# Optimization experiments

Measured on AMD Instinct MI355X. Metric: run time of the kernel, lower is better.

## Reference

```python
"""Two-layer hybrid decoder trunk with parallel head groups (Hymba-style).

Each layer: h <- h + W_out( concat[ DiffAttn(u) * silu(z_A), FoXAttn(u) * silu(z_B) ] ),
with u = RMSNorm(h) and every branch input (q/k/v, gates, forget logits) taken from ONE
combined input projection u @ W_in. 16 learned meta tokens are prepended before layer 0
and dropped at the end; a final RMSNorm is applied.

Inputs:  x (BATCH, SEQ, D_MODEL) float32 plus per-layer parameters stacked on a leading DEPTH axis.
Output:  (BATCH, SEQ, D_MODEL).
"""
import math
import jax, jax.numpy as jnp
from jax import lax
import numpy as np


D_MODEL = 1024
BATCH = 2
SEQ = 8192
DEPTH = 2

N_META = 16
MIX_WIDTH = D_MODEL
DIFF_WIDTH = MIX_WIDTH // 2
FOX_WIDTH = MIX_WIDTH - DIFF_WIDTH
DIFF_QK_DIM = 64
DIFF_V_DIM = 2 * DIFF_QK_DIM
DIFF_HEADS = DIFF_WIDTH // DIFF_V_DIM
FOX_HEAD_DIM = 64
FOX_HEADS = FOX_WIDTH // FOX_HEAD_DIM
ROPE_THETA = 10000.0
Q_BLOCK = 128
NORM_EPS = 1e-6
SPLITS = (DIFF_HEADS * 2 * DIFF_QK_DIM, DIFF_HEADS * 2 * DIFF_QK_DIM, DIFF_WIDTH, DIFF_WIDTH,
          FOX_WIDTH, FOX_WIDTH, FOX_WIDTH, FOX_WIDTH, FOX_HEADS)
PROJ_WIDTH = sum(SPLITS)


def rms_norm(x, g):
    xf = x.astype(jnp.float32)
    y = xf * lax.rsqrt(jnp.mean(xf * xf, axis=-1, keepdims=True) + NORM_EPS)
    return (y * g.astype(jnp.float32)).astype(x.dtype)


def rope(t, pos):
    half = t.shape[-1] // 2
    inv = ROPE_THETA ** (-jnp.arange(half, dtype=jnp.float32) / half)
    ang = pos.astype(jnp.float32)[:, None] * inv[None, :]
    cos, sin = jnp.cos(ang), jnp.sin(ang)
    tf = t.astype(jnp.float32)
    t1, t2 = tf[..., :half], tf[..., half:]
    return jnp.concatenate([t1 * cos - t2 * sin, t2 * cos + t1 * sin], axis=-1).astype(t.dtype)


def sweep_query_blocks(block_fn, q_parts, pos):
    meta_out = block_fn(tuple(q[:, :, :N_META] for q in q_parts), pos[:N_META])

    def to_blocks(q):
        b, h, _, d = q.shape
        return jnp.moveaxis(q[:, :, N_META:].reshape(b, h, -1, Q_BLOCK, d), 2, 0)

    blocks = tuple(to_blocks(q) for q in q_parts)
    pos_blocks = pos[N_META:].reshape(-1, Q_BLOCK)
    outs = lax.map(lambda a: block_fn(a[0], a[1]), (blocks, pos_blocks))
    nb, b, h, t, dv = outs.shape
    real = jnp.moveaxis(outs, 0, 2).reshape(b, h, nb * t, dv)
    return jnp.concatenate([meta_out, real], axis=2)


def hybrid_layer(h, pos, norm_g, w_in, b_forget, lam_q1, lam_k1, lam_q2, lam_k2,
                 subln_g, w_out, lambda_init):
    bsz, length, _ = h.shape
    u = rms_norm(h, norm_g)
    proj = jnp.einsum('bld,dp->blp', u, w_in)
    split_points = np.cumsum(SPLITS)[:-1].tolist()
    dq, dk, dv, dz, fq, fk, fv, fz, f_logit = jnp.split(proj, split_points, axis=-1)

    def diff_qk(t):
        t = t.reshape(bsz, length, DIFF_HEADS, 2, DIFF_QK_DIM).transpose(3, 0, 2, 1, 4)
        return rope(t[0], pos), rope(t[1], pos)

    q1, q2 = diff_qk(dq)
    k1, k2 = diff_qk(dk)
    v_a = dv.reshape(bsz, length, DIFF_HEADS, DIFF_V_DIM).transpose(0, 2, 1, 3)
    lam = (jnp.exp(jnp.sum(lam_q1.astype(jnp.float32) * lam_k1.astype(jnp.float32)))
           - jnp.exp(jnp.sum(lam_q2.astype(jnp.float32) * lam_k2.astype(jnp.float32)))
           + lambda_init)
    d_scale = DIFF_QK_DIM ** -0.5

    def diff_block(qs, qpos):
        qa, qc = qs
        mask = pos[None, :] <= qpos[:, None]

        def probs(q, k):
            s = jnp.einsum('bhqd,bhkd->bhqk', q, k).astype(jnp.float32) * d_scale
            return jax.nn.softmax(jnp.where(mask, s, -jnp.inf), axis=-1)

        p = probs(qa, k1) - lam * probs(qc, k2)
        return jnp.einsum('bhqk,bhkd->bhqd', p.astype(v_a.dtype), v_a)

    o_a = sweep_query_blocks(diff_block, (q1, q2), pos)
    o_a = rms_norm(o_a, subln_g.reshape(DIFF_HEADS, 1, DIFF_V_DIM)) * (1.0 - lambda_init)
    o_a = o_a.transpose(0, 2, 1, 3).reshape(bsz, length, DIFF_WIDTH)

    def fox_heads(t):
        return t.reshape(bsz, length, FOX_HEADS, FOX_HEAD_DIM).transpose(0, 2, 1, 3)

    q_f, k_f, v_f = fox_heads(fq), fox_heads(fk), fox_heads(fv)
    log_f = jax.nn.log_sigmoid(f_logit.astype(jnp.float32) + b_forget.astype(jnp.float32))
    cum = jnp.cumsum(log_f, axis=1).transpose(0, 2, 1)
    f_scale = FOX_HEAD_DIM ** -0.5

    def fox_block(qs, qpos):
        q, c_q = qs
        mask = pos[None, :] <= qpos[:, None]
        s = (jnp.einsum('bhqd,bhkd->bhqk', q, k_f).astype(jnp.float32) * f_scale
             + c_q - cum[:, :, None, :])
        p = jax.nn.softmax(jnp.where(mask, s, -jnp.inf), axis=-1)
        return jnp.einsum('bhqk,bhkd->bhqd', p.astype(v_f.dtype), v_f)

    o_b = sweep_query_blocks(fox_block, (q_f, cum[..., None]), pos)
    o_b = o_b.transpose(0, 2, 1, 3).reshape(bsz, length, FOX_WIDTH)

    mixed = jnp.concatenate([o_a * jax.nn.silu(dz), o_b * jax.nn.silu(fz)], axis=-1)
    return h + jnp.einsum('blm,md->bld', mixed, w_out)


def setup_inputs(seed: int = 0) -> dict:
    key = jax.random.key(seed)
    ks = jax.random.split(key, 14)
    f32 = jnp.float32
    x = jax.random.normal(ks[0], (BATCH, SEQ, D_MODEL), f32)
    meta_tokens = jax.random.normal(ks[1], (N_META, D_MODEL), f32)
    norm_g = 1.0 + 0.02 * jax.random.normal(ks[2], (DEPTH, D_MODEL), f32)
    w_in = jax.random.normal(ks[3], (DEPTH, D_MODEL, PROJ_WIDTH), f32) * D_MODEL ** -0.5
    b_forget = (jnp.linspace(1.0, 6.0, FOX_HEADS, dtype=f32)[None, :]
                + 0.1 * jax.random.normal(ks[4], (DEPTH, FOX_HEADS), f32))
    lam_q1 = 0.1 * jax.random.normal(ks[5], (DEPTH, DIFF_QK_DIM), f32)
    lam_k1 = 0.1 * jax.random.normal(ks[6], (DEPTH, DIFF_QK_DIM), f32)
    lam_q2 = 0.1 * jax.random.normal(ks[7], (DEPTH, DIFF_QK_DIM), f32)
    lam_k2 = 0.1 * jax.random.normal(ks[8], (DEPTH, DIFF_QK_DIM), f32)
    subln_g = 1.0 + 0.02 * jax.random.normal(ks[9], (DEPTH, DIFF_WIDTH), f32)
    w_out = jax.random.normal(ks[10], (DEPTH, MIX_WIDTH, D_MODEL), f32) * MIX_WIDTH ** -0.5
    final_g = 1.0 + 0.02 * jax.random.normal(ks[11], (D_MODEL,), f32)
    return {'x': x, 'meta_tokens': meta_tokens, 'norm_g': norm_g, 'w_in': w_in,
            'b_forget': b_forget, 'lam_q1': lam_q1, 'lam_k1': lam_k1, 'lam_q2': lam_q2,
            'lam_k2': lam_k2, 'subln_g': subln_g, 'w_out': w_out, 'final_g': final_g}


def reference(x, meta_tokens, norm_g, w_in, b_forget, lam_q1, lam_k1, lam_q2, lam_k2,
              subln_g, w_out, final_g):
    bsz, _, dm = x.shape
    meta = jnp.broadcast_to(meta_tokens.astype(x.dtype)[None], (bsz, N_META, dm))
    h = jnp.concatenate([meta, x], axis=1)
    pos = jnp.arange(h.shape[1], dtype=jnp.int32)
    for layer in range(DEPTH):
        lambda_init = 0.8 - 0.6 * math.exp(-0.3 * layer)
        h = hybrid_layer(h, pos, norm_g[layer], w_in[layer], b_forget[layer],
                         lam_q1[layer], lam_k1[layer], lam_q2[layer], lam_k2[layer],
                         subln_g[layer], w_out[layer], lambda_init)
    return rms_norm(h, final_g)[:, N_META:]
```

## Files before the change

kernel.hip:

```cpp
#include <hip/hip_runtime.h>
#include <hip/hip_cooperative_groups.h>
#include <cstdio>
#include <cstdint>
#include <cmath>
namespace cg = cooperative_groups;

#ifndef MK_SINGLE
#define MK_SINGLE 1
#endif

constexpr int MG = 16384;
constexpr int NB = 2, T = 8192, NMETA = 16, LP = 8256, MV = 2 * LP  , MR = 16640, DM = 1024, NP = 4096, PW = 4104, TPB = LP / 64  , NT64 = MV / 64  ;
constexpr float LOG2E = 1.4426950408889634f;
constexpr float C2 = 0.125f * LOG2E;
constexpr float NORM_EPS = 1e-6f;

__device__ __forceinline__ bool row_valid(int R) { if (R >= MV) return false; const int pp = R >= LP ? R - LP : R; return pp >= 48; }
__device__ __forceinline__ int row_pos(int R) { const int pp = R >= LP ? R - LP : R; return pp - 48; }
__device__ __forceinline__ float* hrow(float* out, float* hside, int R) {
    if (R >= MV) return hside + (size_t)(128 + R - MV) * DM;
    const int b = R >= LP ? 1 : 0, pp = R - b * LP;
    if (pp < 64) return hside + (size_t)(b * 64 + pp) * DM;
    return out + ((size_t)b * T + (pp - 64)) * DM;
}
// ... 320 lines not shown
constexpr size_t WS_END = 223 * MiB;
static_assert(WS_HB + (size_t)MR * DM * 2 <= WS_MIX && WS_MIX + (size_t)MR * DM * 2 <= WS_P && WS_P + (size_t)MR * NP * 2 <= WS_END, "ws map");
constexpr int N_DIFF_UNITS = 8 * 65, N_FOX_UNITS = 16 * 33, N_UNITS = N_DIFF_UNITS + N_FOX_UNITS;

constexpr int LDS_BYTES = 147456;
constexpr int LDS_PREF = 132 * 1024, LDS_MISC = 133 * 1024;

struct Frame {
    const float *x, *meta, *norm_g, *w_in, *b_forget, *lq1, *lk1, *lq2, *lk2, *subln_g, *w_out, *final_g;
    float* out; unsigned char* ws;
    unsigned* ctl; float* lam; int* units; float* sumsq; float* cumtot; float* cumloc; float* hside; float* rope;
    bf16 *win_t, *wout_t, *hb, *mix, *P, *mixm;
    ldsp lds; int tid, lane, wave, G, bid;
};

__device__ __forceinline__ unsigned f2bf(float f) { unsigned u = __float_as_uint(f); return (u + 0x7fffu + ((u >> 16) & 1u)) >> 16; }
__device__ __forceinline__ unsigned pk2(float lo, float hi) { return f2bf(lo) | (f2bf(hi) << 16); }
__device__ __forceinline__ void transpose_item(const float* W, int ldw, bool ropemap, const float* g, bf16* WT, int nN, LAS float* scr, int item, int lane) {
    const int nblk = nN / 32, kb = item / nblk, nb = item % nblk, k0 = 64 * kb, n0 = 32 * nb;
    const int n = n0 + (lane & 31);
    int col = n; if (ropemap && n < 1024) { const int p = n & 63; col = (n & ~63) + (p >> 1) + 32 * (p & 1); }
    float wv_[32];
#pragma unroll
    for (int i = 0; i < 32; ++i) { const int kk = 2 * i + (lane >> 5); wv_[i] = W[(size_t)(k0 + kk) * ldw + col]; }
#pragma unroll
    for (int i = 0; i < 32; ++i) { const int kk = 2 * i + (lane >> 5); const float gv = g ? g[k0 + kk] : 1.f; scr[kk * 33 + (lane & 31)] = wv_[i] * gv; }
    asm volatile("s_waitcnt lgkmcnt(0)" ::: "memory");
    const int c = lane & 7;
#pragma unroll
    for (int j = 0; j < 4; ++j) { const int nn = (lane >> 3) + 8 * j; const LAS float* s = scr + (8 * c) * 33 + nn;
        u32x4 o; o.x = pk2(s[0 * 33], s[1 * 33]); o.y = pk2(s[2 * 33], s[3 * 33]); o.z = pk2(s[4 * 33], s[5 * 33]); o.w = pk2(s[6 * 33], s[7 * 33]);
        *(u32x4*)(WT + (size_t)(n0 + nn) * DM + k0 + 8 * c) = o; }
    asm volatile("s_waitcnt lgkmcnt(0)" ::: "memory");
}
__device__ __forceinline__ int unit_cost(int u, const float* bfg) {
    if (u < N_DIFF_UNITS) { const int qi = u % 65; return (qi == 0 ? 1 : 1 + 2 * qi) * 4; }
    const int v = u - N_DIFF_UNITS, qi = v % 33, h = (v / 33) & 7;
    const float rate = 1.44f * 1.65f * log1pf(expf(-bfg[h]));
    const int wt = 6 + (int)(95.0f / (64.0f * rate));
    const int full = (qi == 0 ? 1 : 1 + 4 * qi);
    return (full < wt ? full : wt) * 3;
}
__device__ __forceinline__ void p0_prologue(Frame& F) {
    const int gw = F.bid * 8 + F.wave, NGW = F.G * 8, gt = F.bid * 512 + F.tid, NGT = F.G * 512;
    LAS float* scr = (LAS float*)(F.lds + F.wave * 16384);
    constexpr int I_IN = 16 * (NP / 32), I_OUT = 16 * (DM / 32);
    for (int it = gw; it < 2 * (I_IN + I_OUT); it += NGW) {
        int r = it; const int l = r / (I_IN + I_OUT); r -= l * (I_IN + I_OUT);
        if (r < I_IN) transpose_item(F.w_in + (size_t)l * DM * PW, PW, true, F.norm_g + l * DM, F.win_t + (size_t)l * NP * DM, NP, scr, r, F.lane);
        else transpose_item(F.w_out + (size_t)l * DM * DM, DM, false, nullptr, F.wout_t + (size_t)l * DM * DM, DM, scr, r - I_IN, F.lane);
    }
    for (int m0 = gw * 4; m0 < MG; m0 += NGW * 4) {
        f32x4 v[4][4];
#pragma unroll
        for (int q = 0; q < 4; ++q)
#pragma unroll
            for (int j = 0; j < 4; ++j) v[q][j] = *(const f32x4*)(F.x + (size_t)(m0 + q) * DM + 4 * F.lane + 256 * j);
#pragma unroll
        for (int q = 0; q < 4; ++q) {
            const int m = m0 + q; float ss = 0.f;
#pragma unroll
            for (int j = 0; j < 4; ++j) {
                u32x2 w; w.x = pk2(v[q][j][0], v[q][j][1]); w.y = pk2(v[q][j][2], v[q][j][3]);
                *(u32x2*)(F.hb + (size_t)m * DM + 4 * F.lane + 256 * j) = w;
                ss += (v[q][j][0] * v[q][j][0] + v[q][j][1] * v[q][j][1]) + (v[q][j][2] * v[q][j][2] + v[q][j][3] * v[q][j][3]);
            }
            ss = wave_sum(ss);
            if (F.lane == 0) { F.sumsq[m] = ss; F.sumsq[MG + m] = 0.f; F.sumsq[2 * MG + m] = 0.f; }
        }
    }
    for (int i = gt; i < NMETA * DM; i += NGT) F.hside[i] = F.meta[i];
    for (int i = gt; i < 2 * 48 * (NP / 8); i += NGT) { const int rr = i / (NP / 8), c8 = i % (NP / 8); const int R = (rr / 48) * LP + (rr % 48);
        *(u32x4*)(F.P + (size_t)R * NP + c8 * 8) = (u32x4){0u, 0u, 0u, 0u}; }
    for (int i = gt; i < 8208 * 32; i += NGT) {
        const int pos = i >> 5, j = i & 31;
        const double inv = exp2(-(double)j * (13.287712379549449 / 32.0));
        const double ang = (double)pos * inv;
        double s, c; sincos(ang, &s, &c);
        F.rope[2 * i] = (float)c; F.rope[2 * i + 1] = (float)s;
    }
    if (F.bid == 0) {
        F.ctl[F.tid] = 0u;
        if (F.tid < 2) {
            const int l = F.tid; float s1 = 0.f, s2 = 0.f;
            for (int i = 0; i < 64; ++i) { s1 += F.lq1[l * 64 + i] * F.lk1[l * 64 + i]; s2 += F.lq2[l * 64 + i] * F.lk2[l * 64 + i]; }
            const float li = 0.8f - 0.6f * expf(-0.3f * (float)l);
            F.lam[l] = expf(s1) - expf(s2) + li;
        }
    }
    for (int ul = gw; ul < 2 * N_UNITS; ul += NGW) {
        const int l = ul / N_UNITS, u = ul - l * N_UNITS; const float* bfg = F.b_forget + l * 8;
        const int cu = unit_cost(u, bfg); int cnt = 0;
        for (int v = F.lane; v < N_UNITS; v += 64) { const int cv = unit_cost(v, bfg); cnt += (cv > cu || (cv == cu && v < u)) ? 1 : 0; }
#pragma unroll
        for (int o = 1; o < 64; o <<= 1) cnt += __shfl_xor(cnt, o);
        if (F.lane == 0) F.units[l * N_UNITS + cnt] = u;
    }
}

__device__ __forceinline__ void forget_item(Frame& F, int layer, int tile) {
    const float* W = F.w_in + (size_t)layer * DM * PW + 4096; const float* g = F.norm_g + layer * DM; const float* bfg = F.b_forget + layer * 8;
    ldsp wl = F.lds;
    LAS float* lf = (LAS float*)(F.lds + 40960);
#pragma unroll
    for (int q = 0; q < 2; ++q) { const int kk = F.tid + 512 * q; const float gv = g[kk];
        const f32x4 a = *(const f32x4*)(W + (size_t)kk * PW) * gv, b = *(const f32x4*)(W + (size_t)kk * PW + 4) * gv;
        *(LAS f32x4*)(wl + (kk >> 2) * 144 + (kk & 3) * 32) = a; *(LAS f32x4*)(wl + (kk >> 2) * 144 + (kk & 3) * 32 + 16) = b; }
    __syncthreads();
    const int row_l = F.tid >> 3, kp = F.tid & 7;
    const int fb = tile >> 7, fj = tile & 127; const size_t R0 = (size_t)fb * LP + 64 + 64 * fj;
    const float* xp = (layer == 0 ? F.x : (const float*)F.out) + ((size_t)tile * 64 + row_l) * DM;
    float acc[8] = {0.f, 0.f, 0.f, 0.f, 0.f, 0.f, 0.f, 0.f}; float ss = 0.f;
#pragma unroll 1
    for (int bt = 0; bt < 4; ++bt) {
        f32x4 xv[8];
#pragma unroll
        for (int i = 0; i < 8; ++i) xv[i] = *(const f32x4*)(xp + 4 * (kp + 8 * (bt * 8 + i)));
#pragma unroll
        for (int i = 0; i < 8; ++i) { ldsp wg = wl + (kp + 8 * (bt * 8 + i)) * 144;
#pragma unroll
            for (int e = 0; e < 4; ++e) { const float xe = xv[i][e]; ss += xe * xe;
                const f32x4 wa = *(LAS f32x4*)(wg + e * 32), wb = *(LAS f32x4*)(wg + e * 32 + 16);
                acc[0] += xe * wa[0]; acc[1] += xe * wa[1]; acc[2] += xe * wa[2]; acc[3] += xe * wa[3];
                acc[4] += xe * wb[0]; acc[5] += xe * wb[1]; acc[6] += xe * wb[2]; acc[7] += xe * wb[3]; } }
    }
#pragma unroll
    for (int o = 1; o < 8; o <<= 1) { ss += __shfl_xor(ss, o);
#pragma unroll
        for (int j = 0; j < 8; ++j) acc[j] += __shfl_xor(acc[j], o); }
    float mine = acc[0];
#pragma unroll
    for (int j = 1; j < 8; ++j) mine = (kp == j) ? acc[j] : mine;
    {
        const float xl = mine * rsqrtf(ss * (1.0f / DM) + NORM_EPS) + bfg[kp];
        float v = fminf(xl, 0.f) - log1pf(expf(-fabsf(xl)));
        lf[row_l * 8 + kp] = v;
    }
    __syncthreads();
    if (F.wave == 0) {
        const int seg = F.lane >> 3, j = F.lane & 7;
        float vals[8]; float run = 0.f;
#pragma unroll
        for (int i = 0; i < 8; ++i) { run += lf[(seg * 8 + i) * 8 + j]; vals[i] = run; }
        float inc = run;
#pragma unroll
        for (int o = 8; o < 64; o <<= 1) { const float t_ = __shfl_up(inc, o); if (F.lane >= o) inc += t_; }
        const float excl = inc - run;
#pragma unroll
        for (int i = 0; i < 8; ++i) F.cumloc[(R0 + seg * 8 + i) * 8 + j] = (excl + vals[i]) * LOG2E;
        if (seg == 7) F.cumtot[(fb * TPB + 1 + fj) * 8 + j] = inc * LOG2E;
    }
    __syncthreads();
}

template <int MODE>
__device__ __forceinline__ void meta_item(Frame& F, int layer, int item) {
    LAS float* xT = (LAS float*)(F.lds);
    LAS float* red = (LAS float*)(F.lds + 65536);
    LAS float* rr = (LAS float*)(F.lds + 98304);
    LAS float* lfm = (LAS float*)(F.lds + 98304 + 256);
    const float* W = MODE == 0 ? F.w_in + (size_t)layer * DM * PW : F.w_out + (size_t)layer * DM * DM;
    const int ldw = MODE == 0 ? PW : DM;
    const float* g = F.norm_g + layer * DM;
    for (int idx = F.tid; idx < NMETA * DM; idx += 512) { const int row = idx >> 10, k = idx & 1023;
        float v; if (MODE == 0) v = F.hside[idx]; else v = __uint_as_float((unsigned)F.mixm[idx] << 16);
        xT[k * 16 + row] = v; }
    __syncthreads();
    if (MODE == 0) {
        const int row = F.tid >> 5, l32 = F.tid & 31; float ss = 0.f;
#pragma unroll 8
        for (int i = 0; i < 32; ++i) { const float v = xT[(l32 + 32 * i) * 16 + row]; ss += v * v; }
#pragma unroll
        for (int o = 1; o < 32; o <<= 1) ss += __shfl_xor(ss, o);
        if (l32 == 0) rr[row] = rsqrtf(ss * (1.0f / DM) + NORM_EPS);
    }
    const int c = F.tid & 15, ks = F.tid >> 4;
    const int n = item * 16 + c;
    int col = n; bool colok = true;
    if (MODE == 0) { if (n < 1024) { const int p = n & 63; col = (n & ~63) + (p >> 1) + 32 * (p & 1); } colok = n < PW; if (!colok) col = 0; }
    float acc[16];
#pragma unroll
    for (int r = 0; r < 16; ++r) acc[r] = 0.f;
#pragma unroll 1
    for (int k8 = 0; k8 < 4; ++k8) {
        float wv[8];
#pragma unroll
        for (int i = 0; i < 8; ++i) { const int k = ks * 32 + k8 * 8 + i; wv[i] = W[(size_t)k * ldw + col] * (MODE == 0 ? g[k] : 1.f); }
#pragma unroll
        for (int i = 0; i < 8; ++i) { const int k = ks * 32 + k8 * 8 + i;
#pragma unroll
            for (int q = 0; q < 4; ++q) { const f32x4 xv = *(LAS f32x4*)(xT + k * 16 + 4 * q);
                acc[4 * q] += wv[i] * xv[0]; acc[4 * q + 1] += wv[i] * xv[1]; acc[4 * q + 2] += wv[i] * xv[2]; acc[4 * q + 3] += wv[i] * xv[3]; } }
    }
#pragma unroll
    for (int r = 0; r < 16; ++r) red[(ks * 16 + r) * 16 + c] = colok ? acc[r] : 0.f;
    __syncthreads();
    if (F.tid < 256) {
        const int r = F.tid >> 4;
        float v = 0.f;
#pragma unroll 8
        for (int s_ = 0; s_ < 32; ++s_) v += red[(s_ * 16 + r) * 16 + c];
        if (MODE == 1) { F.hside[r * DM + n] += v; }
        else {
            v *= rr[r];
            if (item < 256) {
                const int pn = n >> 8;
                const int mode = (pn < 4) ? 1 : ((pn == 6 || pn == 7 || pn >= 14) ? 2 : 0);
                if (pn < 2 || pn == 8 || pn == 9) v *= C2;
                const float partner = __shfl_xor(v, 1);
                if (mode == 1) { const int j = (n & 63) >> 1; const float cs = F.rope[(r * 32 + j) * 2], sn = F.rope[(r * 32 + j) * 2 + 1];
                    v = (n & 1) ? (v * cs + partner * sn) : (v * cs - partner * sn); }
                else if (mode == 2) v = v * __builtin_amdgcn_rcpf(1.f + __builtin_amdgcn_exp2f(-v * LOG2E));
                const bf16 o = (bf16)f2bf(v);
                F.P[((size_t)48 + r) * NP + n] = o; F.P[((size_t)LP + 48 + r) * NP + n] = o;
                if (pn == 10 || pn == 11) {
                    float ss = v * v;
#pragma unroll
                    for (int o2 = 1; o2 < 16; o2 <<= 1) ss += __shfl_xor(ss, o2);
                    if (c == 0) atomicMax(F.ctl + 128 + layer * 128 + 32 + ((n - 2560) >> 4), __float_as_uint(ss));
                }
            } else if (c < 8) {
                const float xl = v + F.b_forget[layer * 8 + c];
                lfm[r * 8 + c] = fminf(xl, 0.f) - log1pf(expf(-fabsf(xl)));
            }
        }
    }
    __syncthreads();
    if (MODE == 0 && item == 256 && F.tid < 8) {
        float run = 0.f;
        for (int pp = 0; pp < 64; ++pp) { if (pp >= 48) run += lfm[(pp - 48) * 8 + F.tid];
            F.cumloc[(size_t)pp * 8 + F.tid] = run * LOG2E; F.cumloc[((size_t)LP + pp) * 8 + F.tid] = run * LOG2E; }
        F.cumtot[F.tid] = run * LOG2E; F.cumtot[TPB * 8 + F.tid] = run * LOG2E;
    }
    __syncthreads();
}

__device__ __forceinline__ void split3(float x, unsigned& h, unsigned& m, unsigned& l) {
    h = cvtpk(x, 0.f) & 0xffffu; const float r1 = x - __uint_as_float(h << 16);
    m = cvtpk(r1, 0.f) & 0xffffu; const float r2 = r1 - __uint_as_float(m << 16);
    l = cvtpk(r2, 0.f) & 0xffffu;
}
struct AttnP { const bf16* P; bf16* mixed; const float* cumloc; const float* cumtot; const float* subg; const unsigned* nrm; bf16* mixm; float lam; float one_m_li; };

template <bool DIFF>
__device__ __forceinline__ void attn_unit(const AttnP& A, int b, int h, int qi, ldsp lds) {
    constexpr int DV = DIFF ? 128 : 64, NTD = DV / 32, KP = DIFF ? 272 : 144, VP = DIFF ? 320 : 192, QROWS = DIFF ? 128 : 256, TPQ = QROWS / 64;
    constexpr int STAGE = 64 * KP + 64 * VP + 256, NPIECE = DIFF ? 2 : 1;
    int tid_ = threadIdx.x; asm volatile("" : "+v"(tid_));
    const int tid = tid_, lane = tid & 63, w = __builtin_amdgcn_readfirstlane(tid >> 6), r32 = lane & 31, hi = lane >> 5;
    const int comp = DIFF ? (w >> 2) : 0, wq = DIFF ? (w & 3) : w;
    const int qstart = qi == 0 ? 0 : 64 + QROWS * (qi - 1);
    const int nt = qi == 0 ? 1 : 1 + TPQ * qi;
    const int diag0 = qi == 0 ? 0 : nt - TPQ;
    const int q_pp = qstart + 32 * wq + r32, qmax_w = qstart + 32 * wq + 31;
    const bool store_ok = (qi != 0) || (b == 0 && q_pp >= 48 && q_pp < 64);
    const size_t Rb = (size_t)b * LP;
    const int qcol = DIFF ? h * 128 + comp * 64 : 2048 + h * 64;
    const int kcol = DIFF ? 512 + h * 128 : 2560 + h * 64;
    const int vcol = DIFF ? 1024 + h * 128 : 3072 + h * 64;
    const int zcol = DIFF ? 1536 + h * 128 : 3584 + h * 64;
    const int mcol = DIFF ? h * 128 : 512 + h * 64;
    const bf16* Pq = A.P + (Rb + q_pp) * NP;
    bf16x8 qf[4];
#pragma unroll
    for (int c = 0; c < 4; ++c) qf[c] = *(const bf16x8*)(Pq + qcol + 16 * c + 8 * hi);
    LAS float* pref = (LAS float*)(lds + LDS_PREF);
    u32x4 kreg[NPIECE], vreg[NPIECE]; float clreg = 0.f;
#define LOAD_TILE(kt) do { const bf16* base_ = A.P + (Rb + 64 * (size_t)(kt)) * NP; \
        _Pragma("unroll") for (int i_ = 0; i_ < NPIECE; ++i_) { const int p_ = tid + 512 * i_; const int row_ = DIFF ? (p_ >> 4) : (p_ >> 3); const int c16_ = DIFF ? (p_ & 15) : (p_ & 7); \
            kreg[i_] = *(const u32x4*)(base_ + (size_t)row_ * NP + kcol + c16_ * 8); vreg[i_] = *(const u32x4*)(base_ + (size_t)row_ * NP + vcol + c16_ * 8); } \
        if (!DIFF && tid < 64) clreg = A.cumloc[(Rb + 64 * (size_t)(kt) + tid) * 8 + h]; } while (0)
#define STORE_TILE(st) do { ldsp sb_ = lds + (st) * STAGE; \
        _Pragma("unroll") for (int i_ = 0; i_ < NPIECE; ++i_) { const int p_ = tid + 512 * i_; const int row_ = DIFF ? (p_ >> 4) : (p_ >> 3); const int c16_ = DIFF ? (p_ & 15) : (p_ & 7); \
            *(LAS u32x4*)(sb_ + row_ * KP + c16_ * 16) = kreg[i_]; *(LAS u32x4*)(sb_ + 64 * KP + row_ * VP + c16_ * 16) = vreg[i_]; } \
        if (!DIFF && tid < 64) { unsigned h_, m_, l_; split3(-clreg, h_, m_, l_); *(LAS u32x4*)(sb_ + tid * KP + 128) = (u32x4){h_ | (m_ << 16), l_ | 0x3f800000u, 0x3f803f80u, 0u}; } } while (0)
    int kt0 = 0;
    if (!DIFF) {
        LAS int* kst = (LAS int*)(lds + LDS_MISC + 64);
        if (tid == 0) *kst = nt - 1;
        if (w == 0) {
            float carry = 0.f;
#pragma unroll
            for (int ch = 0; ch < 3; ++ch) {
                const int idx = ch * 64 + lane;
                const float v = idx < TPB ? A.cumtot[(b * TPB + idx) * 8 + h] : 0.f;
                float inc = v;
#pragma unroll
                for (int o = 1; o < 64; o <<= 1) { const float t_ = __shfl_up(inc, o); if (lane >= o) inc += t_; }
                if (idx < TPB) pref[idx] = carry + inc - v;
                if (idx == TPB - 1) pref[TPB] = carry + inc;
                carry += __shfl(inc, 63);
            }
        }
        __syncthreads();
        const float q2 = __uint_as_float(A.nrm[(h) * 2]) + __uint_as_float(A.nrm[(h) * 2 + 1]), k2r = __uint_as_float(A.nrm[(8 + h) * 2]) + __uint_as_float(A.nrm[(8 + h) * 2 + 1]),
                    k2m = (__uint_as_float(A.nrm[32 + h * 4]) + __uint_as_float(A.nrm[32 + h * 4 + 1])) + (__uint_as_float(A.nrm[32 + h * 4 + 2]) + __uint_as_float(A.nrm[32 + h * 4 + 3])), k2 = fmaxf(k2r, k2m);
        const float thr = 2.0f * 1.03f * sqrtf(q2 * k2) + 40.0f;
        if (tid < nt) { if (pref[qstart >> 6] - pref[tid + 1] >= -thr) atomicMin((int*)kst, tid); }
        __syncthreads();
        kt0 = *kst;
    }
    LOAD_TILE(kt0);
    STORE_TILE(kt0 & 1);
    if (kt0 + 1 < nt) LOAD_TILE(kt0 + 1);
    asm volatile("s_waitcnt lgkmcnt(0)\n\ts_barrier" ::: "memory");
    float cq = 0.f;
    if (!DIFF) cq = pref[q_pp >> 6] + A.cumloc[(Rb + q_pp) * 8 + h];
    float mhat = 0.f, l_run = 0.f;
    f32x16 negm;
#pragma unroll
    for (int r = 0; r < 16; ++r) negm[r] = 0.f;
    f32x16 o[NTD];
#pragma unroll
    for (int t = 0; t < NTD; ++t)
#pragma unroll
        for (int r = 0; r < 16; ++r) o[t][r] = 0.f;
    const int trb = (4 * hi + ((lane & 15) >> 2)) * VP + ((lane >> 4) & 1) * 32 + (lane & 3) * 8;
    for (int kt = kt0; kt < nt; ++kt) {
        if (kt + 1 < nt) STORE_TILE((kt + 1) & 1);
        if (kt + 2 < nt) LOAD_TILE(kt + 2);
        if (64 * kt <= qmax_w) {
            ldsp Kb = lds + (kt & 1) * STAGE; ldsp Vb = Kb + 64 * KP;
            bf16x8 kf[8];
#pragma unroll
            for (int c = 0; c < 4; ++c) {
                kf[2 * c] = *(LAS bf16x8*)(Kb + r32 * KP + comp * 128 + c * 32 + hi * 16);
                kf[2 * c + 1] = *(LAS bf16x8*)(Kb + (32 + r32) * KP + comp * 128 + c * 32 + hi * 16);
            }
            __builtin_amdgcn_sched_barrier(0);
            f32x16 s0 = negm, s1 = negm;
            bf16x8 ka0, ka1, qa;
            if (!DIFF) {
                ka0 = *(LAS bf16x8*)(Kb + r32 * KP + 128); ka1 = *(LAS bf16x8*)(Kb + (32 + r32) * KP + 128);
                unsigned h_, m_, l_; split3(cq - pref[kt], h_, m_, l_);
                u32x4 qa_ = (u32x4){0x3f803f80u, 0x3f80u | (h_ << 16), m_ | (l_ << 16), 0u};
                if (hi) qa_ = (u32x4){0u, 0u, 0u, 0u};
                qa = __builtin_bit_cast(bf16x8, qa_);
            }
            __builtin_amdgcn_s_setprio(1);
            if (!DIFF) { s0 = __builtin_amdgcn_mfma_f32_32x32x16_bf16(ka0, qa, s0, 0, 0, 0); s1 = __builtin_amdgcn_mfma_f32_32x32x16_bf16(ka1, qa, s1, 0, 0, 0); }
#pragma unroll
            for (int c = 0; c < 4; ++c) {
                s0 = __builtin_amdgcn_mfma_f32_32x32x16_bf16(kf[2 * c], qf[c], s0, 0, 0, 0);
                s1 = __builtin_amdgcn_mfma_f32_32x32x16_bf16(kf[2 * c + 1], qf[c], s1, 0, 0, 0);
            }
            __builtin_amdgcn_s_setprio(0);
            s16x4 vlo[8], vhi[8];
#pragma unroll
            for (int t = 0; t < 2; ++t)
#pragma unroll
                for (int j = 0; j < 4; ++j) { vlo[t * 4 + j] = vtr(Vb + trb + (16 * j) * VP + t * 64); vhi[t * 4 + j] = vtr(Vb + trb + (16 * j + 8) * VP + t * 64); }
            __builtin_amdgcn_sched_barrier(0);
            if (kt == 0 || kt >= diag0) {
#pragma unroll
                for (int r = 0; r < 16; ++r) { const int kpp = 64 * kt + crow(r, hi);
                    if (kpp < 48 || kpp > q_pp) s0[r] = -INFINITY;
                    if (kpp + 32 < 48 || kpp + 32 > q_pp) s1[r] = -INFINITY; }
            }
            float ma = fmaxf(fmaxf(s0[0], s0[1]), s1[0]), mb = fmaxf(fmaxf(s0[2], s0[3]), s1[1]);
            ma = fmaxf(fmaxf(ma, s1[2]), s1[3]);
#pragma unroll
            for (int r = 4; r < 16; r += 4) { ma = fmaxf(fmaxf(ma, s0[r]), s0[r + 1]); mb = fmaxf(fmaxf(mb, s0[r + 2]), s0[r + 3]); ma = fmaxf(fmaxf(ma, s1[r]), s1[r + 1]); mb = fmaxf(fmaxf(mb, s1[r + 2]), s1[r + 3]); }
            const float rm = swap32_max(fmaxf(ma, mb));
            if (kt == kt0 || __any(rm > 8.0f)) {
                const float dl = (kt == kt0) ? ((rm == -INFINITY) ? 0.f : rm) : fmaxf(rm, 0.f);
                mhat += dl;
#pragma unroll
                for (int r = 0; r < 16; ++r) { s0[r] -= dl; s1[r] -= dl; negm[r] = -mhat; }
                const float f = (kt == kt0) ? 1.0f : __builtin_amdgcn_exp2f(-dl);
                l_run *= f;
#pragma unroll
                for (int t = 0; t < NTD; ++t)
#pragma unroll
                    for (int r = 0; r < 16; ++r) o[t][r] *= f;
            }
            float psa = 0.f, psb = 0.f;
#pragma unroll
            for (int r = 0; r < 16; ++r) { s0[r] = __builtin_amdgcn_exp2f(s0[r]); s1[r] = __builtin_amdgcn_exp2f(s1[r]); psa += s0[r]; asm("" : "+v"(psa)); psb += s1[r]; asm("" : "+v"(psb)); }
            l_run += psa + psb;
            bf16x8 pw[4];
#pragma unroll
            for (int j = 0; j < 4; ++j) {
                u32x4 pk;
                if (j < 2) { const int rb = 8 * (j & 1); pk.x = cvtpk(s0[rb], s0[rb + 1]); pk.y = cvtpk(s0[rb + 2], s0[rb + 3]); pk.z = cvtpk(s0[rb + 4], s0[rb + 5]); pk.w = cvtpk(s0[rb + 6], s0[rb + 7]); }
                else { const int rb = 8 * (j & 1); pk.x = cvtpk(s1[rb], s1[rb + 1]); pk.y = cvtpk(s1[rb + 2], s1[rb + 3]); pk.z = cvtpk(s1[rb + 4], s1[rb + 5]); pk.w = cvtpk(s1[rb + 6], s1[rb + 7]); }
                pw[j] = __builtin_bit_cast(bf16x8, pk);
            }
            __builtin_amdgcn_sched_barrier(0);
            __builtin_amdgcn_s_setprio(1);
#pragma unroll
            for (int t = 0; t < 2; ++t)
#pragma unroll
                for (int j = 0; j < 4; ++j) {
                    const bf16x8 vf = (bf16x8){vlo[t * 4 + j][0], vlo[t * 4 + j][1], vlo[t * 4 + j][2], vlo[t * 4 + j][3], vhi[t * 4 + j][0], vhi[t * 4 + j][1], vhi[t * 4 + j][2], vhi[t * 4 + j][3]};
                    o[t] = __builtin_amdgcn_mfma_f32_32x32x16_bf16(vf, pw[j], o[t], 0, 0, 0);
                }
            if (DIFF) {
#pragma unroll
                for (int t = 2; t < NTD; ++t)
#pragma unroll
                    for (int j = 0; j < 4; ++j) { vlo[(t - 2) * 4 + j] = vtr(Vb + trb + (16 * j) * VP + t * 64); vhi[(t - 2) * 4 + j] = vtr(Vb + trb + (16 * j + 8) * VP + t * 64); }
                __builtin_amdgcn_sched_barrier(0);
#pragma unroll
                for (int t = 2; t < NTD; ++t)
#pragma unroll
                    for (int j = 0; j < 4; ++j) {
                        const int i = (t - 2) * 4 + j;
                        const bf16x8 vf = (bf16x8){vlo[i][0], vlo[i][1], vlo[i][2], vlo[i][3], vhi[i][0], vhi[i][1], vhi[i][2], vhi[i][3]};
                        o[t] = __builtin_amdgcn_mfma_f32_32x32x16_bf16(vf, pw[j], o[t], 0, 0, 0);
                    }
            }
            __builtin_amdgcn_s_setprio(0);
        }
        asm volatile("s_waitcnt lgkmcnt(0)\n\ts_barrier" ::: "memory");
    }
#undef LOAD_TILE
#undef STORE_TILE
    const float lt = swap32_sum(l_run);
    const float inv = lt > 0.f ? 1.0f / lt : 0.f;
    const size_t Rq = Rb + q_pp;
    bf16* mrow = (qi != 0) ? A.mixed + ((size_t)b * T + (q_pp - 64)) * DM : A.mixm + (size_t)((q_pp - 48) & 15) * DM;
    if (!DIFF) {
        if (store_ok) {
#pragma unroll
            for (int t = 0; t < NTD; ++t)
#pragma unroll
                for (int g = 0; g < 4; ++g) {
                    const int dv0 = 32 * t + 8 * g + 4 * hi;
                    const u32x2 z = *(const u32x2*)(A.P + Rq * NP + zcol + dv0);
                    u32x2 wv; wv.x = cvtpk(o[t][4 * g] * inv * bf_lo(z.x), o[t][4 * g + 1] * inv * bf_hi(z.x)); wv.y = cvtpk(o[t][4 * g + 2] * inv * bf_lo(z.y), o[t][4 * g + 3] * inv * bf_hi(z.y));
                    *(u32x2*)(mrow + mcol + dv0) = wv;
                }
        }
    } else {
        LAS float* xch = (LAS float*)lds;
        if (comp == 1) {
            const float f = inv * A.lam;
#pragma unroll
            for (int t = 0; t < NTD; ++t)
#pragma unroll
                for (int r = 0; r < 16; ++r) xch[(t * 16 + r) * 256 + wq * 64 + lane] = o[t][r] * f;
        }
        __syncthreads();
        if (comp == 0) {
            float ss = 0.f;
#pragma unroll
            for (int t = 0; t < NTD; ++t)
#pragma unroll
                for (int r = 0; r < 16; ++r) { const float v = o[t][r] * inv - xch[(t * 16 + r) * 256 + wq * 64 + lane]; o[t][r] = v; ss += v * v; }
            ss = swap32_sum(ss);
            const float rn = rsqrtf(ss * (1.0f / 128.0f) + NORM_EPS) * A.one_m_li;
            if (store_ok) {
#pragma unroll
                for (int t = 0; t < NTD; ++t)
#pragma unroll
                    for (int g = 0; g < 4; ++g) {
                        const int dv0 = 32 * t + 8 * g + 4 * hi;
                        const u32x2 z = *(const u32x2*)(A.P + Rq * NP + zcol + dv0);
                        const f32x4 sg = *(const f32x4*)(A.subg + h * 128 + dv0);
                        u32x2 wv; wv.x = cvtpk(o[t][4 * g] * rn * sg[0] * bf_lo(z.x), o[t][4 * g + 1] * rn * sg[1] * bf_hi(z.x));
                        wv.y = cvtpk(o[t][4 * g + 2] * rn * sg[2] * bf_lo(z.y), o[t][4 * g + 3] * rn * sg[3] * bf_hi(z.y));
                        *(u32x2*)(mrow + mcol + dv0) = wv;
                    }
            }
        }
        __syncthreads();
    }
}

__device__ __forceinline__ void attn_phase(Frame& F, int layer, int rep) {
    AttnP A; A.P = F.P; A.mixed = F.mix; A.cumloc = F.cumloc; A.cumtot = F.cumtot; A.subg = F.subln_g + layer * 512; A.nrm = F.ctl + 128 + layer * 128; A.mixm = F.mixm;
    A.lam = F.lam[layer]; A.one_m_li = 1.0f - (0.8f - 0.6f * expf(-0.3f * (float)layer));
    LAS int* cur = (LAS int*)(F.lds + LDS_MISC);
    unsigned* counter = F.ctl + 16 * (layer + 1) + 4 * rep;
    for (;;) {
        if (F.tid == 0) *cur = (int)atomicAdd(counter, 1u);
        __syncthreads();
        const int idx = *cur;
        __syncthreads();
        if (idx >= N_UNITS) break;
        const int u = F.units[layer * N_UNITS + idx];
        if (u < N_DIFF_UNITS) {
#ifndef NO_DIFF
            const int bh = u / 65, qi = u % 65; attn_unit<true>(A, bh >> 2, bh & 3, qi, F.lds);
#endif
        }
#ifndef NO_FOX
        else { const int v = u - N_DIFF_UNITS; const int bh = v / 33, qi = v % 33; attn_unit<false>(A, bh >> 3, bh & 7, qi, F.lds); }
#endif
    }
}

__device__ __forceinline__ void final_phase(Frame& F) {
    const int gw = F.bid * 8 + F.wave, NGW = F.G * 8;
    for (int m = gw; m < NB * T; m += NGW) {
        const float rs = rsqrtf(F.sumsq[2 * MG + m] * (1.0f / DM) + NORM_EPS);
        float* p = F.out + (size_t)m * DM;
#pragma unroll
        for (int j = 0; j < 4; ++j) { const f32x4 v = *(const f32x4*)(p + 4 * F.lane + 256 * j); const f32x4 g = *(const f32x4*)(F.final_g + 4 * F.lane + 256 * j); *(f32x4*)(p + 4 * F.lane + 256 * j) = v * rs * g; }
    }
}

#define XB_TMO      128
#define XB_XCNT(j)  (256  + 64 * (j))
#define XB_XSUB(j)  (1280 + 64 * (j))
#define XB_XGEN(j)  (2304 + 64 * (j))
#define XB_TOP      3328
#define XB_TOPGEN   3392
#define XCD_BAR_WORDS 3456
#define XB_SPIN_CAP (1u << 18)

__device__ __forceinline__ unsigned xb_ld(unsigned* p)              { return __hip_atomic_load(p, __ATOMIC_RELAXED, __HIP_MEMORY_SCOPE_AGENT); }
__device__ __forceinline__ unsigned xb_add(unsigned* p, unsigned v) { return __hip_atomic_fetch_add(p, v, __ATOMIC_RELAXED, __HIP_MEMORY_SCOPE_AGENT); }
__device__ __forceinline__ unsigned xb_xcc_id() { return (unsigned)__builtin_amdgcn_s_getreg((3 << 11) | 20) & 0xFu; }
#define XB_SPIN(cond, bar) do { unsigned _sp = 0; while (cond) { __builtin_amdgcn_s_sleep(1); \
    if ((++_sp & 255u) == 0u) { if (xb_ld(&(bar)[XB_TMO])) break; if (_sp > XB_SPIN_CAP) { atomicAdd(&(bar)[XB_TMO], 1u); break; } } } } while (0)

struct XcdBarrier {
    unsigned* bar; unsigned x;
    volatile LAS unsigned* st;
};

__device__ __forceinline__ XcdBarrier xcd_barrier_post(unsigned* bar, volatile LAS unsigned* st) {
    XcdBarrier b; b.bar = bar; b.x = xb_xcc_id(); b.st = st;
    if (threadIdx.x == 0) (void)xb_add(&bar[XB_XCNT(b.x)], 1u);
    return b;
}
__device__ __forceinline__ void xcd_barrier_complete(unsigned* bar, unsigned x, unsigned& nloc, unsigned& nx) {
    const unsigned G = gridDim.x * gridDim.y * gridDim.z;
    unsigned sum, cnt, mine, sp = 0u;
    for (;;) {
        sum = 0u; cnt = 0u; mine = 0u;
#pragma unroll
        for (unsigned j = 0; j < 16; ++j) { const unsigned c = xb_ld(&bar[XB_XCNT(j)]); sum += c; cnt += (c > 0u) ? 1u : 0u; mine = (j == x) ? c : mine; }
        if (sum == G) break;
        __builtin_amdgcn_s_sleep(1);
        if ((++sp & 255u) == 0u) { if (xb_ld(&bar[XB_TMO])) break; if (sp > XB_SPIN_CAP) { atomicAdd(&bar[XB_TMO], 1u); break; } }
    }
    nloc = mine > 0u ? mine : 1u; nx = cnt > 0u ? cnt : 1u;
}

__device__ __forceinline__ void xcd_barrier(const XcdBarrier& b) {
    asm volatile("s_waitcnt vmcnt(0)" ::: "memory");
    __syncthreads();
    if (threadIdx.x == 0) {
        unsigned* bar = b.bar;
        __builtin_amdgcn_s_waitcnt(0);
        unsigned nloc = b.st[0], nx = b.st[1];
        if (nloc == 0u) { xcd_barrier_complete(bar, b.x, nloc, nx); b.st[0] = nloc; b.st[1] = nx; }
        const unsigned old = xb_add(&bar[XB_XSUB(b.x)], 1u);
        const unsigned gen = old / nloc;
        if (old + 1u == (gen + 1u) * nloc) {
            __builtin_amdgcn_fence(__ATOMIC_RELEASE, "agent");
            asm volatile("s_waitcnt vmcnt(0)" ::: "memory");
            const unsigned og = xb_add(&bar[XB_TOP], 1u);
            const unsigned tg = og / nx;
            if (og + 1u == (tg + 1u) * nx) xb_add(&bar[XB_TOPGEN], 1u);
            else XB_SPIN(xb_ld(&bar[XB_TOPGEN]) == tg, bar);
            __builtin_amdgcn_fence(__ATOMIC_ACQUIRE, "agent");
            xb_add(&bar[XB_XGEN(b.x)], 1u);
            asm volatile("s_waitcnt vmcnt(0)" ::: "memory");
        } else {
            XB_SPIN(xb_ld(&bar[XB_XGEN(b.x)]) == gen, bar);
            __builtin_amdgcn_fence(__ATOMIC_ACQUIRE, "agent");
            asm volatile("s_waitcnt vmcnt(0)" ::: "memory");
        }
    }
    __syncthreads();
}

struct Args { const float* in[12]; float* out; unsigned char* ws; int ph_lo, ph_hi; };
typedef const __attribute__((address_space(4))) Args* kargp;
__device__ __forceinline__ void make_frame(Frame& F, ldsp lds) {
    kargp ap = (kargp)__builtin_amdgcn_kernarg_segment_ptr();
    asm volatile("" : "+s"(ap));
    int tid = threadIdx.x; asm volatile("" : "+v"(tid));
    F.lds = lds; F.tid = tid; F.lane = tid & 63; F.wave = __builtin_amdgcn_readfirstlane(tid >> 6); F.G = gridDim.x; F.bid = blockIdx.x;
    F.x = ap->in[0]; F.meta = ap->in[1]; F.norm_g = ap->in[2]; F.w_in = ap->in[3]; F.b_forget = ap->in[4]; F.lq1 = ap->in[5]; F.lk1 = ap->in[6]; F.lq2 = ap->in[7]; F.lk2 = ap->in[8];
    F.subln_g = ap->in[9]; F.w_out = ap->in[10]; F.final_g = ap->in[11]; F.out = ap->out; F.ws = ap->ws;
    unsigned char* ws = ap->ws;
    F.ctl = (unsigned*)(ws + WS_CTL); F.lam = (float*)(ws + WS_LAM); F.units = (int*)(ws + WS_UNITS); F.sumsq = (float*)(ws + WS_SUMSQ); F.cumtot = (float*)(ws + WS_CUMTOT); F.cumloc = (float*)(ws + WS_CUMLOC);
    F.hside = (float*)(ws + WS_HSIDE); F.rope = (float*)(ws + WS_ROPE); F.win_t = (bf16*)(ws + WS_WIN); F.wout_t = (bf16*)(ws + WS_WOUT); F.hb = (bf16*)(ws + WS_HB); F.mix = (bf16*)(ws + WS_MIX); F.P = (bf16*)(ws + WS_P); F.mixm = (bf16*)(ws + WS_HSIDE + 128 * 1024);
}
__global__ void __launch_bounds__(512) hymba_fwd(Args args) {
    extern __shared__ __attribute__((aligned(16))) unsigned char lds_raw[];
    const ldsp lds = (ldsp)lds_raw;
    const int lo = args.ph_lo, hi = args.ph_hi;
    const bool fuse_final = (lo == 0 && hi == 8 && gridDim.x == 256);
    volatile LAS unsigned* bst = (volatile LAS unsigned*)(lds + LDS_MISC + 128);
    if (threadIdx.x < 2) bst[threadIdx.x] = 0u;
    __syncthreads();
    XcdBarrier xbar; xbar.bar = (unsigned*)(args.ws + WS_BAR); xbar.x = 0; xbar.st = bst;
    if (hi - lo > 1) xbar = xcd_barrier_post((unsigned*)(args.ws + WS_BAR), bst);
    if (lo < 0) cg::this_grid().sync();
#define IN(k) (lo <= (k) && (k) < hi)
#define SEAM(k) do { if (IN(k) && IN((k) + 1)) { xcd_barrier(xbar); } } while (0)
#ifndef REP_PRO
#define REP_PRO 1
#endif
#ifndef REP_IN
#define REP_IN 1
#endif
#ifndef REP_ATTN
#define REP_ATTN 1
#endif
    if (IN(0)) { for (int rep = 0; rep < REP_PRO; ++rep) { Frame F; make_frame(F, lds); p0_prologue(F); if (rep + 1 < REP_PRO) xcd_barrier(xbar); } }
    SEAM(0);
#pragma unroll 1
    for (int layer = 0; layer < 2; ++layer) {
        const int pb = 1 + 3 * layer;
        if (IN(pb)) { for (int rep = 0; rep < REP_IN; ++rep) {
#ifndef NO_FORGET
            { Frame F; make_frame(F, lds); for (int tile = F.bid; tile < MG / 64; tile += F.G) forget_item(F, layer, tile);
              for (int it = F.G - 1 - F.bid; it < 257; it += F.G) meta_item<0>(F, layer, it); }
#endif
#ifndef NO_GIN
            { Frame F; make_frame(F, lds);
              pg8::Gemm g{F.hb, F.win_t + (size_t)layer * NP * DM, MG, NP, DM}; pg8::StaticOrder S; S.init(MG, NP, F.G, F.bid);
              pg8::EpiIn E{F.P, F.sumsq + layer * MG, F.rope, F.ctl + 128 + layer * 128};
              pg8::gemm_phase<pg8::EpiIn, pg8::StaticOrder, true, true>(F.lds, g, S, E); }
#endif
        } }
        SEAM(pb);
        if (IN(pb + 1)) { for (int rep = 0; rep < REP_ATTN; ++rep) { Frame F; make_frame(F, lds); attn_phase(F, layer, rep); } }
        SEAM(pb + 1);
        if (IN(pb + 2)) {
#ifndef NO_GOUT
            Frame F; make_frame(F, lds);
            if (layer == 0) { for (int it = F.bid; it < DM / 16; it += F.G) meta_item<1>(F, layer, it); }
            pg8::Gemm g{F.mix, F.wout_t + (size_t)layer * DM * DM, MG, DM, DM}; pg8::StaticOrder S; S.init(MG, DM, F.G, F.bid);
            if (layer == 1 && fuse_final) {
                pg8::EpiOutFinal E{(const float*)F.out, F.out, F.sumsq + 2 * MG, F.ctl + 448, F.final_g};
                pg8::gemm_phase<pg8::EpiOutFinal, pg8::StaticOrder, true, true>(F.lds, g, S, E);
            } else {
                pg8::EpiOut E{layer == 0 ? F.x : (const float*)F.out, F.out, F.hb, F.sumsq + (layer + 1) * MG, layer == 0 ? 1 : 0};
                pg8::gemm_phase<pg8::EpiOut, pg8::StaticOrder, true, true>(F.lds, g, S, E);
            }
#endif
        }
        if (!(layer == 1 && fuse_final)) SEAM(pb + 2);
    }
    if (IN(7) && !fuse_final) { Frame F; make_frame(F, lds); final_phase(F); }
#undef IN
#undef SEAM
}

extern "C" void kernel_launch(void* const* d_in, const int* in_sizes, int n_in, void* d_out, int out_size, void* d_ws, size_t ws_size, hipStream_t stream) {
    static int grid = 0;
    if (grid == 0) {
        if (n_in != 12 || out_size != NB * T * DM || ws_size < WS_END) { fprintf(stderr, "kernel_launch: unexpected shapes (n_in %d out %d ws %zu)\n", n_in, out_size, ws_size); grid = -1; return; }
        int dev = 0, cus = 0, per_cu = 0;
        (void)hipGetDevice(&dev); (void)hipDeviceGetAttribute(&cus, hipDeviceAttributeMultiprocessorCount, dev);
        if (hipFuncSetAttribute((const void*)hymba_fwd, hipFuncAttributeMaxDynamicSharedMemorySize, LDS_BYTES) != hipSuccess) { fprintf(stderr, "kernel_launch: hipFuncSetAttribute failed\n"); grid = -1; return; }
        if (hipOccupancyMaxActiveBlocksPerMultiprocessor(&per_cu, (const void*)hymba_fwd, 512, LDS_BYTES) != hipSuccess || per_cu < 1) per_cu = 1;
        (void)hipGetLastError();
        grid = cus * per_cu;
        if (grid <= 0) grid = 256;
    }
    if (grid < 0) return;
    Args a{};
    for (int i = 0; i < 12; ++i) a.in[i] = (const float*)d_in[i];
    a.out = (float*)d_out; a.ws = (unsigned char*)d_ws;
#if MK_SINGLE
    (void)hipMemsetAsync((unsigned char*)d_ws + WS_BAR, 0, 16384, stream);
    a.ph_lo = 0; a.ph_hi = 8;
    void* kargs[] = {&a};
    hipError_t e = hipLaunchCooperativeKernel((const void*)hymba_fwd, dim3(grid), dim3(512), kargs, LDS_BYTES, stream);
    if (e != hipSuccess) fprintf(stderr, "cooperative launch failed: %s (grid %d)\n", hipGetErrorString(e), grid);
#else
    for (int p = 0; p < 8; ++p) {
        a.ph_lo = p; a.ph_hi = p + 1;
        hipLaunchKernelGGL(hymba_fwd, dim3(grid), dim3(512), LDS_BYTES, stream, a);
    }
#endif
}
```

Before: 1.322 ms.

## Interleave QK, softmax and PV MFMAs and simplify tile prefetch pipeline

Restructures the attention inner loop so the second half of the QK MFMAs and the PV MFMAs are interleaved with masking, max and exp2 work on the other score half, pinned in place with sched barriers. The online-softmax rescale now runs after the PV accumulation, using the previous running max, and the special first-tile path is removed. The global-to-LDS prefetch drops from two tiles ahead to one: the next tile is loaded before compute and stored after it, followed by a plain barrier. The aim is to hide exp and VALU latency behind matrix-core work, at the cost of less memory prefetch depth and a risk of larger exponent ranges on the first tile.

```diff
diff --git a/kernel.hip b/kernel.hip
--- a/kernel.hip
+++ b/kernel.hip
@@ -646,8 +646,7 @@
     }
     LOAD_TILE(kt0);
     STORE_TILE(kt0 & 1);
-    if (kt0 + 1 < nt) LOAD_TILE(kt0 + 1);
-    asm volatile("s_waitcnt lgkmcnt(0)\n\ts_barrier" ::: "memory");
+    __syncthreads();
     float cq = 0.f;
     if (!DIFF) cq = pref[q_pp >> 6] + A.cumloc[(Rb + q_pp) * 8 + h];
     float mhat = 0.f, l_run = 0.f;
@@ -660,19 +659,29 @@
 #pragma unroll
         for (int r = 0; r < 16; ++r) o[t][r] = 0.f;
     const int trb = (4 * hi + ((lane & 15) >> 2)) * VP + ((lane >> 4) & 1) * 32 + (lane & 3) * 8;
+#pragma unroll
+    for (int c = 0; c < 4; ++c) asm volatile("" : "+v"(qf[c]));
     for (int kt = kt0; kt < nt; ++kt) {
-        if (kt + 1 < nt) STORE_TILE((kt + 1) & 1);
-        if (kt + 2 < nt) LOAD_TILE(kt + 2);
+        if (kt + 1 < nt) LOAD_TILE(kt + 1);
         if (64 * kt <= qmax_w) {
             ldsp Kb = lds + (kt & 1) * STAGE; ldsp Vb = Kb + 64 * KP;
+#define SB() __builtin_amdgcn_sched_barrier(0)
+#define MFMA_(a_, b_, c_) __builtin_amdgcn_mfma_f32_32x32x16_bf16((a_), (b_), (c_), 0, 0, 0)
+#define MAXH(S) fmaxf(fmaxf(fmaxf(fmaxf(fmaxf(S[0], S[1]), S[2]), fmaxf(fmaxf(S[6], S[7]), fmaxf(fmaxf(S[10], S[11]), fmaxf(S[14], S[15])))), fmaxf(fmaxf(S[3], S[4]), S[5])), fmaxf(fmaxf(S[8], S[9]), fmaxf(S[12], S[13])))
+#define EXP4(S, b_) do { _Pragma("unroll") for (int r_ = (b_); r_ < (b_) + 4; ++r_) { S[r_] = __builtin_amdgcn_exp2f(S[r_]); ps += S[r_]; asm("" : "+v"(ps)); } } while (0)
+#define CVT8(S, b_) __builtin_bit_cast(bf16x8, (u32x4){cvtpk(S[(b_)], S[(b_) + 1]), cvtpk(S[(b_) + 2], S[(b_) + 3]), cvtpk(S[(b_) + 4], S[(b_) + 5]), cvtpk(S[(b_) + 6], S[(b_) + 7])})
+#define MASKH(S, off_) do { _Pragma("unroll") for (int r_ = 0; r_ < 16; ++r_) { const int kpp_ = 64 * kt + (off_) + crow(r_, hi); if (kpp_ < 48 || kpp_ > q_pp) S[r_] = -INFINITY; } } while (0)
+#define VREAD(jb_) do { _Pragma("unroll") for (int t_ = 0; t_ < NTD; ++t_) _Pragma("unroll") for (int jj_ = 0; jj_ < 2; ++jj_) { \
+                vlo[t_ * 2 + jj_] = vtr(Vb + trb + (16 * ((jb_) + jj_)) * VP + t_ * 64); vhi[t_ * 2 + jj_] = vtr(Vb + trb + (16 * ((jb_) + jj_) + 8) * VP + t_ * 64); } } while (0)
+#define PVM(t_, jj_, jb_) do { const int i_ = (t_) * 2 + (jj_); const bf16x8 vf_ = (bf16x8){vlo[i_][0], vlo[i_][1], vlo[i_][2], vlo[i_][3], vhi[i_][0], vhi[i_][1], vhi[i_][2], vhi[i_][3]}; \
+                o[(t_)] = MFMA_(vf_, pw[(jb_) + (jj_)], o[(t_)]); } while (0)
+            const bool dg = (kt == 0 || kt >= diag0);
             bf16x8 kf[8];
 #pragma unroll
             for (int c = 0; c < 4; ++c) {
                 kf[2 * c] = *(LAS bf16x8*)(Kb + r32 * KP + comp * 128 + c * 32 + hi * 16);
                 kf[2 * c + 1] = *(LAS bf16x8*)(Kb + (32 + r32) * KP + comp * 128 + c * 32 + hi * 16);
             }
-            __builtin_amdgcn_sched_barrier(0);
-            f32x16 s0 = negm, s1 = negm;
             bf16x8 ka0, ka1, qa;
             if (!DIFF) {
                 ka0 = *(LAS bf16x8*)(Kb + r32 * KP + 128); ka1 = *(LAS bf16x8*)(Kb + (32 + r32) * KP + 128);
@@ -681,82 +690,77 @@
                 if (hi) qa_ = (u32x4){0u, 0u, 0u, 0u};
                 qa = __builtin_bit_cast(bf16x8, qa_);
             }
+            SB();
+            f32x16 s0 = negm, s1 = negm;
             __builtin_amdgcn_s_setprio(1);
-            if (!DIFF) { s0 = __builtin_amdgcn_mfma_f32_32x32x16_bf16(ka0, qa, s0, 0, 0, 0); s1 = __builtin_amdgcn_mfma_f32_32x32x16_bf16(ka1, qa, s1, 0, 0, 0); }
-#pragma unroll
-            for (int c = 0; c < 4; ++c) {
-                s0 = __builtin_amdgcn_mfma_f32_32x32x16_bf16(kf[2 * c], qf[c], s0, 0, 0, 0);
-                s1 = __builtin_amdgcn_mfma_f32_32x32x16_bf16(kf[2 * c + 1], qf[c], s1, 0, 0, 0);
-            }
+            if (!DIFF) s0 = MFMA_(ka0, qa, s0);
+#pragma unroll
+            for (int c = 0; c < 4; ++c) s0 = MFMA_(kf[2 * c], qf[c], s0);
+            SB();
+            s16x4 vlo[2 * NTD], vhi[2 * NTD];
+            VREAD(0);
+            if (!DIFF) s1 = MFMA_(ka1, qa, s1);
+            SB();
+            float ps = 0.f, m0, m1;
+            bf16x8 pw[4];
+            s1 = MFMA_(kf[1], qf[0], s1); SB();
+            if (dg) MASKH(s0, 0);
+            m0 = MAXH(s0); asm("" : "+v"(m0)); SB();
+            s1 = MFMA_(kf[3], qf[1], s1); SB();
+            EXP4(s0, 0); SB();
+            s1 = MFMA_(kf[5], qf[2], s1); SB();
+            EXP4(s0, 4); SB();
+            s1 = MFMA_(kf[7], qf[3], s1); SB();
+            EXP4(s0, 8); EXP4(s0, 12);
+            pw[0] = CVT8(s0, 0); pw[1] = CVT8(s0, 8);
+            SB();
+            if (DIFF) {
+                PVM(0, 0, 0); SB(); if (dg) MASKH(s1, 32); m1 = MAXH(s1); asm("" : "+v"(m1)); SB();
+                PVM(1, 0, 0); SB(); EXP4(s1, 0); SB();
+                PVM(2, 0, 0); SB(); EXP4(s1, 4); SB();
+                PVM(3, 0, 0); SB(); EXP4(s1, 8); SB();
+                PVM(0, 1, 0); SB(); EXP4(s1, 12); SB();
+                PVM(1, 1, 0); SB(); pw[2] = CVT8(s1, 0); SB();
+                PVM(2, 1, 0); SB(); pw[3] = CVT8(s1, 8); SB();
+                PVM(3, 1, 0); SB();
+            } else {
+                PVM(0, 0, 0); SB(); if (dg) MASKH(s1, 32); m1 = MAXH(s1); asm("" : "+v"(m1)); EXP4(s1, 0); SB();
+                PVM(1, 0, 0); SB(); EXP4(s1, 4); EXP4(s1, 8); SB();
+                PVM(0, 1, 0); SB(); EXP4(s1, 12); pw[2] = CVT8(s1, 0); SB();
+                PVM(1, 1, 0); SB(); pw[3] = CVT8(s1, 8); SB();
+            }
+            VREAD(2);
+            const float rm = swap32_max(fmaxf(m0, m1));
+            l_run += ps;
+            SB();
+#pragma unroll
+            for (int jj = 0; jj < 2; ++jj)
+#pragma unroll
+                for (int t = 0; t < NTD; ++t) PVM(t, jj, 2);
             __builtin_amdgcn_s_setprio(0);
-            s16x4 vlo[8], vhi[8];
-#pragma unroll
-            for (int t = 0; t < 2; ++t)
-#pragma unroll
-                for (int j = 0; j < 4; ++j) { vlo[t * 4 + j] = vtr(Vb + trb + (16 * j) * VP + t * 64); vhi[t * 4 + j] = vtr(Vb + trb + (16 * j + 8) * VP + t * 64); }
-            __builtin_amdgcn_sched_barrier(0);
-            if (kt == 0 || kt >= diag0) {
-#pragma unroll
-                for (int r = 0; r < 16; ++r) { const int kpp = 64 * kt + crow(r, hi);
-                    if (kpp < 48 || kpp > q_pp) s0[r] = -INFINITY;
-                    if (kpp + 32 < 48 || kpp + 32 > q_pp) s1[r] = -INFINITY; }
-            }
-            float ma = fmaxf(fmaxf(s0[0], s0[1]), s1[0]), mb = fmaxf(fmaxf(s0[2], s0[3]), s1[1]);
-            ma = fmaxf(fmaxf(ma, s1[2]), s1[3]);
-#pragma unroll
-            for (int r = 4; r < 16; r += 4) { ma = fmaxf(fmaxf(ma, s0[r]), s0[r + 1]); mb = fmaxf(fmaxf(mb, s0[r + 2]), s0[r + 3]); ma = fmaxf(fmaxf(ma, s1[r]), s1[r + 1]); mb = fmaxf(fmaxf(mb, s1[r + 2]), s1[r + 3]); }
-            const float rm = swap32_max(fmaxf(ma, mb));
-            if (kt == kt0 || __any(rm > 8.0f)) {
-                const float dl = (kt == kt0) ? ((rm == -INFINITY) ? 0.f : rm) : fmaxf(rm, 0.f);
+            if (__any(rm > 8.0f)) {
+                const float dl = fmaxf(rm, 0.f);
                 mhat += dl;
 #pragma unroll
-                for (int r = 0; r < 16; ++r) { s0[r] -= dl; s1[r] -= dl; negm[r] = -mhat; }
-                const float f = (kt == kt0) ? 1.0f : __builtin_amdgcn_exp2f(-dl);
+                for (int r = 0; r < 16; ++r) negm[r] = -mhat;
+                const float f = __builtin_amdgcn_exp2f(-dl);
                 l_run *= f;
 #pragma unroll
                 for (int t = 0; t < NTD; ++t)
 #pragma unroll
                     for (int r = 0; r < 16; ++r) o[t][r] *= f;
             }
-            float psa = 0.f, psb = 0.f;
-#pragma unroll
-            for (int r = 0; r < 16; ++r) { s0[r] = __builtin_amdgcn_exp2f(s0[r]); s1[r] = __builtin_amdgcn_exp2f(s1[r]); psa += s0[r]; asm("" : "+v"(psa)); psb += s1[r]; asm("" : "+v"(psb)); }
-            l_run += psa + psb;
-            bf16x8 pw[4];
-#pragma unroll
-            for (int j = 0; j < 4; ++j) {
-                u32x4 pk;
-                if (j < 2) { const int rb = 8 * (j & 1); pk.x = cvtpk(s0[rb], s0[rb + 1]); pk.y = cvtpk(s0[rb + 2], s0[rb + 3]); pk.z = cvtpk(s0[rb + 4], s0[rb + 5]); pk.w = cvtpk(s0[rb + 6], s0[rb + 7]); }
-                else { const int rb = 8 * (j & 1); pk.x = cvtpk(s1[rb], s1[rb + 1]); pk.y = cvtpk(s1[rb + 2], s1[rb + 3]); pk.z = cvtpk(s1[rb + 4], s1[rb + 5]); pk.w = cvtpk(s1[rb + 6], s1[rb + 7]); }
-                pw[j] = __builtin_bit_cast(bf16x8, pk);
-            }
-            __builtin_amdgcn_sched_barrier(0);
-            __builtin_amdgcn_s_setprio(1);
-#pragma unroll
-            for (int t = 0; t < 2; ++t)
-#pragma unroll
-                for (int j = 0; j < 4; ++j) {
-                    const bf16x8 vf = (bf16x8){vlo[t * 4 + j][0], vlo[t * 4 + j][1], vlo[t * 4 + j][2], vlo[t * 4 + j][3], vhi[t * 4 + j][0], vhi[t * 4 + j][1], vhi[t * 4 + j][2], vhi[t * 4 + j][3]};
-                    o[t] = __builtin_amdgcn_mfma_f32_32x32x16_bf16(vf, pw[j], o[t], 0, 0, 0);
-                }
-            if (DIFF) {
-#pragma unroll
-                for (int t = 2; t < NTD; ++t)
-#pragma unroll
-                    for (int j = 0; j < 4; ++j) { vlo[(t - 2) * 4 + j] = vtr(Vb + trb + (16 * j) * VP + t * 64); vhi[(t - 2) * 4 + j] = vtr(Vb + trb + (16 * j + 8) * VP + t * 64); }
-                __builtin_amdgcn_sched_barrier(0);
-#pragma unroll
-                for (int t = 2; t < NTD; ++t)
-#pragma unroll
-                    for (int j = 0; j < 4; ++j) {
-                        const int i = (t - 2) * 4 + j;
-                        const bf16x8 vf = (bf16x8){vlo[i][0], vlo[i][1], vlo[i][2], vlo[i][3], vhi[i][0], vhi[i][1], vhi[i][2], vhi[i][3]};
-                        o[t] = __builtin_amdgcn_mfma_f32_32x32x16_bf16(vf, pw[j], o[t], 0, 0, 0);
-                    }
-            }
-            __builtin_amdgcn_s_setprio(0);
-        }
-        asm volatile("s_waitcnt lgkmcnt(0)\n\ts_barrier" ::: "memory");
+#undef SB
+#undef MFMA_
+#undef MAXH
+#undef EXP4
+#undef CVT8
+#undef MASKH
+#undef VREAD
+#undef PVM
+        }
+        if (kt + 1 < nt) STORE_TILE((kt + 1) & 1);
+        __syncthreads();
     }
 #undef LOAD_TILE
 #undef STORE_TILE
```

Result: no change. 1.316 ms (-0.4%).
